# Optimization experiments

Measured on AMD Instinct MI355X. Metric: run time of the kernel, lower is better.

Reference implementation:

```python
"""Hybrid bidirectional encoder trunk: 2 layers over a 2-D token grid (row = t // GRID_W, col = t % GRID_W).

Each layer:  x += 0.5*SwiGLU(RMSNorm(x));  x += Mixer(RMSNorm(x));  x += 0.5*SwiGLU(RMSNorm(x))
  even layer Mixer: one combined projection -> [A: global GQA with qk-RMSNorm + 2-D axial rotary |
                     B: windowed (+-128) GQA with 1-D rotary and per-head sink logit] -> concat -> out proj
  odd  layer Mixer: 2-D neighbourhood attention (min(8,ROWS) x 16 clamped window, learned 2-D relative bias)
Final RMSNorm.
Input  x: (BATCH, SEQ, D_MODEL) float32.  Output: (BATCH, SEQ, D_MODEL).
"""
import jax, jax.numpy as jnp
from jax import lax
import numpy as np

D_MODEL = 1024
BATCH = 1
SEQ = 16384
DEPTH = 2

HEAD_DIM = 64
A_HEADS = 8
A_KV = 2
B_HEADS = 8
B_KV = 2
C_HEADS = 16
D_FF = 2816
GRID_W = 64
Q_BLOCK = 128
WINDOW = 128
NA_KH = 8
NA_KW = 16
ROPE_THETA = 10000.0
EPS = 1e-6
EVEN_IN = (A_HEADS + 2 * A_KV + B_HEADS + 2 * B_KV) * HEAD_DIM
EVEN_OUT = (A_HEADS + B_HEADS) * HEAD_DIM
ODD_IN = 3 * C_HEADS * HEAD_DIM
ODD_OUT = C_HEADS * HEAD_DIM
NEG_INF = -1e30


def rms_norm(x, g):
    xf = x.astype(jnp.float32)
    y = xf * lax.rsqrt(jnp.mean(xf * xf, axis=-1, keepdims=True) + EPS)
    return (y * g.astype(jnp.float32)).astype(x.dtype)


def swiglu(h, w_gate, w_up, w_down):
    return (jax.nn.silu(h @ w_gate) * (h @ w_up)) @ w_down


def rope_cos_sin(pos, dim):
    inv = ROPE_THETA ** (-jnp.arange(0, dim, 2, dtype=jnp.float32) / dim)
    ang = pos.astype(jnp.float32)[:, None] * inv[None, :]
    return jnp.cos(ang), jnp.sin(ang)


def apply_rope(x, cos, sin):
    half = x.shape[-1] // 2
    c = cos[None, :, None, :].astype(x.dtype)
    s = sin[None, :, None, :].astype(x.dtype)
    x1, x2 = x[..., :half], x[..., half:]
    return jnp.concatenate([x1 * c - x2 * s, x1 * s + x2 * c], axis=-1)


def apply_axial_rope(x, cos_r, sin_r, cos_c, sin_c):
    half = x.shape[-1] // 2
    return jnp.concatenate([apply_rope(x[..., :half], cos_r, sin_r),
                            apply_rope(x[..., half:], cos_c, sin_c)], axis=-1)


def global_gqa(q, k, v):
    bsz, s_len, h, d = q.shape
    kv = k.shape[2]
    g = h // kv
    nb = s_len // Q_BLOCK
    scale = HEAD_DIM ** -0.5
    qb = q.reshape(bsz, nb, Q_BLOCK, kv, g, d).transpose(1, 0, 2, 3, 4, 5)

    def block(qi):
        s = jnp.einsum('bqkgd,bskd->bkgqs', qi, k, preferred_element_type=jnp.float32) * scale
        p = jax.nn.softmax(s, axis=-1).astype(v.dtype)
        return jnp.einsum('bkgqs,bskd->bqkgd', p, v)

    o = lax.map(block, qb)
    return o.transpose(1, 0, 2, 3, 4, 5).reshape(bsz, s_len, h * d)


def windowed_gqa_sink(q, k, v, sink):
    bsz, s_len, h, d = q.shape
    kv = k.shape[2]
    g = h // kv
    nb = s_len // Q_BLOCK
    scale = HEAD_DIM ** -0.5
    qb = q.reshape(bsz, nb, Q_BLOCK, kv, g, d)
    pad = ((0, 0), (Q_BLOCK, Q_BLOCK), (0, 0), (0, 0))
    kb = jnp.pad(k, pad).reshape(bsz, nb + 2, Q_BLOCK, kv, d)
    vb = jnp.pad(v, pad).reshape(bsz, nb + 2, Q_BLOCK, kv, d)
    k_slab = jnp.concatenate([kb[:, :-2], kb[:, 1:-1], kb[:, 2:]], axis=2)
    v_slab = jnp.concatenate([vb[:, :-2], vb[:, 1:-1], vb[:, 2:]], axis=2)
    s = jnp.einsum('bnqkgd,bnskd->bnkgqs', qb, k_slab, preferred_element_type=jnp.float32) * scale
    blk = jnp.arange(nb)[:, None, None] * Q_BLOCK
    qpos = blk + jnp.arange(Q_BLOCK)[None, :, None]
    kpos = blk - Q_BLOCK + jnp.arange(3 * Q_BLOCK)[None, None, :]
    valid = (jnp.abs(qpos - kpos) <= WINDOW) & (kpos >= 0) & (kpos < s_len)
    s = jnp.where(valid[None, :, None, None], s, NEG_INF)
    sk = sink.astype(jnp.float32).reshape(kv, g)[None, None, :, :, None]
    m = jnp.maximum(jnp.max(s, axis=-1), sk)
    p = jnp.exp(s - m[..., None])
    denom = jnp.sum(p, axis=-1) + jnp.exp(sk - m)
    p = (p / denom[..., None]).astype(v.dtype)
    o = jnp.einsum('bnkgqs,bnskd->bnqkgd', p, v_slab)
    return o.reshape(bsz, s_len, h * d)


def neighbourhood_attention(q, k, v, rel_bias, rows):
    bsz, s_len, h, d = q.shape
    kh = min(NA_KH, rows)
    kw = NA_KW
    scale = HEAD_DIM ** -0.5
    qg = q.reshape(bsz, rows, GRID_W, h, d)
    kg = k.reshape(bsz, rows, GRID_W, h, d)
    vg = v.reshape(bsz, rows, GRID_W, h, d)
    cols = jnp.arange(GRID_W)
    col_start = jnp.clip(cols - kw // 2, 0, GRID_W - kw)
    col_idx = col_start[:, None] + jnp.arange(kw)[None, :]
    col_bias_idx = col_idx - cols[:, None] + (NA_KW - 1)

    def row_fn(args):
        q_r, r = args
        rs = jnp.clip(r - kh // 2, 0, rows - kh)
        k_rows = lax.dynamic_slice_in_dim(kg, rs, kh, axis=1)
        v_rows = lax.dynamic_slice_in_dim(vg, rs, kh, axis=1)
        k_win = k_rows[:, :, col_idx]
        v_win = v_rows[:, :, col_idx]
        row_bias_idx = rs + jnp.arange(kh) - r + (NA_KH - 1)
        bias = rel_bias[:, row_bias_idx[:, None, None], col_bias_idx[None, :, :]]
        s = jnp.einsum('bchd,bacwhd->bhcaw', q_r, k_win, preferred_element_type=jnp.float32) * scale
        s = s + bias.transpose(0, 2, 1, 3)[None].astype(jnp.float32)
        p = jax.nn.softmax(s.reshape(bsz, h, GRID_W, kh * kw), axis=-1)
        p = p.reshape(s.shape).astype(v.dtype)
        return jnp.einsum('bhcaw,bacwhd->bchd', p, v_win)

    o = lax.map(row_fn, (qg.transpose(1, 0, 2, 3, 4), jnp.arange(rows)))
    return o.transpose(1, 0, 2, 3, 4).reshape(bsz, s_len, h * d)


def even_mixer(h, w_in, q_gain, k_gain, sink, w_out, rope1, rope_axial):
    bsz, s_len, _ = h.shape
    proj = h @ w_in
    sizes = [A_HEADS * HEAD_DIM, A_KV * HEAD_DIM, A_KV * HEAD_DIM,
             B_HEADS * HEAD_DIM, B_KV * HEAD_DIM, B_KV * HEAD_DIM]
    cuts = list(np.cumsum(sizes)[:-1])
    qa, ka, va, qb, kb, vb = jnp.split(proj, cuts, axis=-1)
    hd = lambda t: t.reshape(bsz, s_len, -1, HEAD_DIM)
    qa, ka, va, qb, kb, vb = map(hd, (qa, ka, va, qb, kb, vb))
    qa = apply_axial_rope(rms_norm(qa, q_gain), *rope_axial)
    ka = apply_axial_rope(rms_norm(ka, k_gain), *rope_axial)
    oa = global_gqa(qa, ka, va)
    qb = apply_rope(qb, *rope1)
    kb = apply_rope(kb, *rope1)
    ob = windowed_gqa_sink(qb, kb, vb, sink)
    return jnp.concatenate([oa, ob], axis=-1) @ w_out


def odd_mixer(h, w_qkv, rel_bias, w_out, rows):
    bsz, s_len, _ = h.shape
    q, k, v = jnp.split(h @ w_qkv, 3, axis=-1)
    q = q.reshape(bsz, s_len, C_HEADS, HEAD_DIM)
    k = k.reshape(bsz, s_len, C_HEADS, HEAD_DIM)
    v = v.reshape(bsz, s_len, C_HEADS, HEAD_DIM)
    return neighbourhood_attention(q, k, v, rel_bias, rows) @ w_out


def setup_inputs(seed: int = 0) -> dict:
    key = jax.random.key(seed)
    ks = iter(jax.random.split(key, 32))
    f32 = jnp.float32
    n_even = (DEPTH + 1) // 2
    n_odd = DEPTH // 2

    def w(shape, fan_in):
        return jax.random.normal(next(ks), shape, f32) * (fan_in ** -0.5)

    def gain(shape):
        return 1.0 + 0.1 * jax.random.normal(next(ks), shape, f32)

    return {
        "x": jax.random.normal(next(ks), (BATCH, SEQ, D_MODEL), f32),
        "ffn1_norm": gain((DEPTH, D_MODEL)),
        "ffn1_w_gate": w((DEPTH, D_MODEL, D_FF), D_MODEL),
        "ffn1_w_up": w((DEPTH, D_MODEL, D_FF), D_MODEL),
        "ffn1_w_down": w((DEPTH, D_FF, D_MODEL), D_FF),
        "mix_norm": gain((DEPTH, D_MODEL)),
        "ffn2_norm": gain((DEPTH, D_MODEL)),
        "ffn2_w_gate": w((DEPTH, D_MODEL, D_FF), D_MODEL),
        "ffn2_w_up": w((DEPTH, D_MODEL, D_FF), D_MODEL),
        "ffn2_w_down": w((DEPTH, D_FF, D_MODEL), D_FF),
        "even_w_in": w((n_even, D_MODEL, EVEN_IN), D_MODEL),
        "a_q_norm": gain((n_even, HEAD_DIM)),
        "a_k_norm": gain((n_even, HEAD_DIM)),
        "b_sink": 0.5 * jax.random.normal(next(ks), (n_even, B_HEADS), f32),
        "even_w_out": w((n_even, EVEN_OUT, D_MODEL), EVEN_OUT),
        "odd_w_qkv": w((n_odd, D_MODEL, ODD_IN), D_MODEL),
        "c_rel_bias": 0.1 * jax.random.normal(next(ks), (n_odd, C_HEADS, 2 * NA_KH - 1, 2 * NA_KW - 1), f32),
        "odd_w_out": w((n_odd, ODD_OUT, D_MODEL), ODD_OUT),
        "final_norm": gain((D_MODEL,)),
    }


def reference(x, ffn1_norm, ffn1_w_gate, ffn1_w_up, ffn1_w_down, mix_norm,
              ffn2_norm, ffn2_w_gate, ffn2_w_up, ffn2_w_down,
              even_w_in, a_q_norm, a_k_norm, b_sink, even_w_out,
              odd_w_qkv, c_rel_bias, odd_w_out, final_norm):
    s_len = x.shape[1]
    rows = s_len // GRID_W
    pos = jnp.arange(s_len)
    rope1 = rope_cos_sin(pos, HEAD_DIM)
    cos_r, sin_r = rope_cos_sin(pos // GRID_W, HEAD_DIM // 2)
    cos_c, sin_c = rope_cos_sin(pos % GRID_W, HEAD_DIM // 2)
    rope_axial = (cos_r, sin_r, cos_c, sin_c)
    for layer in range(DEPTH):
        i = layer // 2
        h = rms_norm(x, ffn1_norm[layer])
        x = x + 0.5 * swiglu(h, ffn1_w_gate[layer], ffn1_w_up[layer], ffn1_w_down[layer])
        h = rms_norm(x, mix_norm[layer])
        if layer % 2 == 0:
            x = x + even_mixer(h, even_w_in[i], a_q_norm[i], a_k_norm[i], b_sink[i],
                               even_w_out[i], rope1, rope_axial)
        else:
            x = x + odd_mixer(h, odd_w_qkv[i], c_rel_bias[i], odd_w_out[i], rows)
        h = rms_norm(x, ffn2_norm[layer])
        x = x + 0.5 * swiglu(h, ffn2_w_gate[layer], ffn2_w_up[layer], ffn2_w_down[layer])
    return rms_norm(x, final_norm)
```

## Files before the change

### kernel.hip

```cpp
#include <hip/hip_runtime.h>
#include <hip/hip_cooperative_groups.h>
#include <hip/hip_bf16.h>
#include <cstdio>
#include <cstdint>
#include <cmath>
namespace cg = cooperative_groups;

constexpr int SEQ = 16384, DMODEL = 1024, DFF = 2816, NGU = 2 * DFF;
constexpr float RMS_EPS = 1e-6f;
constexpr float LOG2E = 1.4426950408889634f;
constexpr float QSCALE = 0.125f * 1.4426950408889634f;

namespace pg8 {
#define PG8_LAS __attribute__((address_space(3)))
typedef unsigned short bf16_t;
typedef short bf16x8 __attribute__((ext_vector_type(8)));
typedef float f32x4 __attribute__((ext_vector_type(4)));
typedef unsigned u32x4 __attribute__((ext_vector_type(4)));
#define WT_RSRC(base) __builtin_amdgcn_make_buffer_rsrc((void*)(base), 0, 0x7fffffff, 0x00020000)
#define WT_STORE16(rsrc, byteoff, v) __builtin_amdgcn_raw_buffer_store_b128((v), (rsrc), (int)(byteoff), 0, 16)
constexpr int BM = 256, BK = 64, HALF = 128, HTB = HALF * BK * 2  , STAGE_BYTES = 8 * HTB, NXCD = 8, WGM = 8;

__host__ __device__ __forceinline__ int lds_byte(int r, int c) { const int st = (r >> 4) * 2 + (c >> 5), rr = r & 15, cc = c & 31, ob = rr * 64 + cc * 2; return st * 1024 + (ob ^ (((ob >> 9) & 1) << 5)); }
__host__ __device__ __forceinline__ void stage_rc(int b, int& R, int& C) { const int st = b / 1024, sb = b % 1024, swz = sb ^ (((sb >> 9) & 1) << 5); R = (st >> 1) * 16 + swz / 64; C = (st & 1) * 32 + (swz % 64) / 2; }
__host__ __device__ __forceinline__ int perm32(int rho) { const int n = rho >> 4, i = rho & 15; return 8 * (i >> 2) + 4 * n + (i & 3); }

struct Unit { int pm, pn; };
struct Gemm { const bf16_t* A; const bf16_t* Bt; int M, N, K; };

struct StaticOrder {
    int nM, nN, nwg, G, c;
    __host__ __device__ void init(int M, int N, int G_, int c_) { nM = M / BM; nN = N / BM; nwg = nM * nN; G = G_; c = c_; }
    __host__ __device__ bool next(int i, Unit& u) const {
        const long L = (long)i * G + c; if (L >= nwg) return false;
        int wgid = (int)L; { const int q = nwg / NXCD, r = nwg % NXCD, xcd = wgid % NXCD, off = wgid / NXCD; wgid = (xcd < r ? xcd * (q + 1) : r * (q + 1) + (xcd - r) * q) + off; }
        const int nig = WGM * nN, gid = wgid / nig, fm = gid * WGM, gsz = (nM - fm) < WGM ? (nM - fm) : WGM;
        u.pm = fm + ((wgid % nig) % gsz); u.pn = (wgid % nig) / gsz; return true;
    }
    __device__ __forceinline__ void a_ready(const Unit&) const {}
    __device__ __forceinline__ void done(const Unit&) const {}
};

__device__ __forceinline__ unsigned cvt_pk_bf16(float lo, float hi) { unsigned r; asm volatile("v_cvt_pk_bf16_f32 %0, %1, %2" : "=v"(r) : "v"(lo), "v"(hi)); return r; }
typedef unsigned long long u64;
__device__ __forceinline__ float row_scale(const u64* sq, unsigned row) {
    return __builtin_amdgcn_rsqf((float)sq[row] * (1.f / (1048576.f * 1024.f)) + 1e-6f);
}
constexpr int SCALE_LDS = 131072 + 1024;
__device__ __forceinline__ float silu_mul(float g, float u) { return g * u * __builtin_amdgcn_rcpf(1.f + __builtin_amdgcn_exp2f(-1.4426950408889634f * g)); }

struct EpiGU {
    static constexpr bool PERM = true, AFTER_DRAIN = false, HAS_PRE = true;
    bf16_t* ACT; const u64* sq; u64* sqz;
    __device__ __forceinline__ void pre_first(const Unit& u, PG8_LAS unsigned char* lds, int tid) const {
        if (tid < 256) ((PG8_LAS float*)(lds + SCALE_LDS))[tid] = row_scale(sq, u.pm * BM + tid);
    }
    __device__ __forceinline__ void operator()(const f32x4 (&acc)[2][2][4][2], const Unit& u, const Unit& nx, bool has_next, int par, PG8_LAS unsigned char* lds, int tid, int wr, int wc, int fr, int fq) const {
        u64 nsq = 0; const bool ld = has_next && tid < 256; if (ld) nsq = sq[nx.pm * BM + tid];
        const PG8_LAS float* sc = (const PG8_LAS float*)(lds + SCALE_LDS) + par * 256;
        const unsigned rl0 = wr * 64 + fr, row0 = u.pm * BM + rl0, col0 = u.pn * 128 + wc * 32 + 8 * fq; const auto rs_ = WT_RSRC(ACT);
        const bool zr = (u.pn == 0) && (wc == 0) && (fq == 0);
#pragma unroll
        for (int ai = 0; ai < 2; ++ai) {
#pragma unroll
            for (int m = 0; m < 4; ++m) { const unsigned row = row0 + ai * HALF + m * 16; const float s = sc[rl0 + ai * HALF + m * 16]; if (zr) sqz[row] = 0ull;
                const f32x4 g0 = acc[ai][0][m][0] * s, g1 = acc[ai][0][m][1] * s, u0 = acc[ai][1][m][0] * s, u1 = acc[ai][1][m][1] * s;
                u32x4 w; w.x = cvt_pk_bf16(silu_mul(g0[0], u0[0]), silu_mul(g0[1], u0[1])); w.y = cvt_pk_bf16(silu_mul(g0[2], u0[2]), silu_mul(g0[3], u0[3]));
                w.z = cvt_pk_bf16(silu_mul(g1[0], u1[0]), silu_mul(g1[1], u1[1])); w.w = cvt_pk_bf16(silu_mul(g1[2], u1[2]), silu_mul(g1[3], u1[3]));
                WT_STORE16(rs_, (row * 2816u + col0) * 2u, w); }
            __builtin_amdgcn_sched_barrier(0);
        }
        if (ld) ((PG8_LAS float*)(lds + SCALE_LDS))[(par ^ 1) * 256 + tid] = __builtin_amdgcn_rsqf((float)nsq * (1.f / (1048576.f * 1024.f)) + 1e-6f);
    }
};
template <bool F32IN> struct EpiRes {
    static constexpr bool PERM = true, AFTER_DRAIN = false, HAS_PRE = false;
    const float* in_f32; bf16_t* xb; u64* sqa; float alpha;
    __device__ __forceinline__ void finish(const f32x4& v0, const f32x4& v1, unsigned off, float& ss) const {
        u32x4 w; w.x = cvt_pk_bf16(v0[0], v0[1]); w.y = cvt_pk_bf16(v0[2], v0[3]); w.z = cvt_pk_bf16(v1[0], v1[1]); w.w = cvt_pk_bf16(v1[2], v1[3]);
        WT_STORE16(WT_RSRC(xb), off * 2u, w);
        ss += ((v0[0] * v0[0] + v0[1] * v0[1]) + (v0[2] * v0[2] + v0[3] * v0[3])) + ((v1[0] * v1[0] + v1[1] * v1[1]) + (v1[2] * v1[2] + v1[3] * v1[3]));
    }
    __device__ __forceinline__ void operator()(const f32x4 (&acc)[2][2][4][2], const Unit& u, int wr, int wc, int fr, int fq) const {
        const unsigned row0 = u.pm * BM + wr * 64 + fr, col0 = u.pn * BM + wc * 32 + 8 * fq;
        if constexpr (F32IN) {
#pragma unroll
            for (int ai = 0; ai < 2; ++ai)
#pragma unroll
                for (int mp = 0; mp < 2; ++mp) {
                    f32x4 o[2][2][2];
#pragma unroll
                    for (int mm = 0; mm < 2; ++mm)
#pragma unroll
                        for (int bj = 0; bj < 2; ++bj) { const unsigned off = (row0 + ai * HALF + (2 * mp + mm) * 16) * 1024u + col0 + bj * HALF;
                            o[mm][bj][0] = *(const f32x4*)(in_f32 + off); o[mm][bj][1] = *(const f32x4*)(in_f32 + (off + 4u)); }
#pragma unroll
                    for (int mm = 0; mm < 2; ++mm) { const int m = 2 * mp + mm; const unsigned row = row0 + ai * HALF + m * 16; float ss = 0.f;
#pragma unroll
                        for (int bj = 0; bj < 2; ++bj) finish(o[mm][bj][0] + acc[ai][bj][m][0] * alpha, o[mm][bj][1] + acc[ai][bj][m][1] * alpha, row * 1024u + col0 + bj * HALF, ss);
                        ss += __shfl_xor(ss, 16); ss += __shfl_xor(ss, 32);
                        if (fq == 0) atomicAdd(sqa + row, (u64)(ss * 1048576.f)); }
                    __builtin_amdgcn_sched_barrier(0);
                }
        } else {
            u32x4 t[2][4][2];
#pragma unroll
            for (int ai = 0; ai < 2; ++ai)
#pragma unroll
                for (int m = 0; m < 4; ++m)
#pragma unroll
                    for (int bj = 0; bj < 2; ++bj) t[ai][m][bj] = *(const u32x4*)(xb + ((row0 + ai * HALF + m * 16) * 1024u + col0 + bj * HALF));
            __builtin_amdgcn_sched_barrier(0);
#pragma unroll
            for (int ai = 0; ai < 2; ++ai) {
#pragma unroll
                for (int m = 0; m < 4; ++m) { const unsigned row = row0 + ai * HALF + m * 16; float ss = 0.f;
#pragma unroll
                    for (int bj = 0; bj < 2; ++bj) { const u32x4 w0 = t[ai][m][bj];
                        const f32x4 o0 = {__builtin_bit_cast(float, w0.x << 16), __builtin_bit_cast(float, w0.x & 0xffff0000u), __builtin_bit_cast(float, w0.y << 16), __builtin_bit_cast(float, w0.y & 0xffff0000u)};
                        const f32x4 o1 = {__builtin_bit_cast(float, w0.z << 16), __builtin_bit_cast(float, w0.z & 0xffff0000u), __builtin_bit_cast(float, w0.w << 16), __builtin_bit_cast(float, w0.w & 0xffff0000u)};
                        finish(o0 + acc[ai][bj][m][0] * alpha, o1 + acc[ai][bj][m][1] * alpha, row * 1024u + col0 + bj * HALF, ss); }
                    ss += __shfl_xor(ss, 16); ss += __shfl_xor(ss, 32);
                    if (fq == 0) atomicAdd(sqa + row, (u64)(ss * 1048576.f)); }
                __builtin_amdgcn_sched_barrier(0);
            }
        }
    }
};
struct EpiNull {
    static constexpr bool PERM = true, AFTER_DRAIN = false, HAS_PRE = false;
    float* sink;
    __device__ __forceinline__ void operator()(const f32x4 (&acc)[2][2][4][2], const Unit& u, int wr, int wc, int fr, int fq) const {
        float s = 0.f;
#pragma unroll
        for (int a = 0; a < 2; ++a)
#pragma unroll
            for (int b = 0; b < 2; ++b)
#pragma unroll
                for (int m = 0; m < 4; ++m)
#pragma unroll
                    for (int n = 0; n < 2; ++n) s += acc[a][b][m][n][0] + acc[a][b][m][n][1] + acc[a][b][m][n][2] + acc[a][b][m][n][3];
        if (s == 123.456f) sink[0] = s;
    }
};
struct EpiProj {
    static constexpr bool PERM = true, AFTER_DRAIN = false, HAS_PRE = true;
    bf16_t* O; unsigned ldc; const u64* sq; u64* sqz; int qcols; float qscale;
    __device__ __forceinline__ void pre_first(const Unit& u, PG8_LAS unsigned char* lds, int tid) const {
        if (tid < 256) ((PG8_LAS float*)(lds + SCALE_LDS))[tid] = row_scale(sq, u.pm * BM + tid);
    }
    __device__ __forceinline__ void operator()(const f32x4 (&acc)[2][2][4][2], const Unit& u, const Unit& nx, bool has_next, int par, PG8_LAS unsigned char* lds, int tid, int wr, int wc, int fr, int fq) const {
        u64 nsq = 0; const bool ld = has_next && tid < 256; if (ld) nsq = sq[nx.pm * BM + tid];
        const PG8_LAS float* sc = (const PG8_LAS float*)(lds + SCALE_LDS) + par * 256;
        const unsigned rl0 = wr * 64 + fr, row0 = u.pm * BM + rl0, col0 = u.pn * BM + wc * 32 + 8 * fq; const auto rs_ = WT_RSRC(O);
        const float cs = (u.pn * BM < qcols) ? qscale : 1.f;
        const bool zr = (u.pn == 0) && (wc == 0) && (fq == 0);
#pragma unroll
        for (int ai = 0; ai < 2; ++ai) {
#pragma unroll
            for (int m = 0; m < 4; ++m) { const unsigned row = row0 + ai * HALF + m * 16; const float s = sc[rl0 + ai * HALF + m * 16] * cs; if (zr) sqz[row] = 0ull;
#pragma unroll
                for (int bj = 0; bj < 2; ++bj) { const f32x4 v0 = acc[ai][bj][m][0] * s, v1 = acc[ai][bj][m][1] * s;
                    u32x4 w; w.x = cvt_pk_bf16(v0[0], v0[1]); w.y = cvt_pk_bf16(v0[2], v0[3]); w.z = cvt_pk_bf16(v1[0], v1[1]); w.w = cvt_pk_bf16(v1[2], v1[3]);
                    WT_STORE16(rs_, (row * ldc + col0 + bj * HALF) * 2u, w); } }
            __builtin_amdgcn_sched_barrier(0);
        }
        if (ld) ((PG8_LAS float*)(lds + SCALE_LDS))[(par ^ 1) * 256 + tid] = __builtin_amdgcn_rsqf((float)nsq * (1.f / (1048576.f * 1024.f)) + 1e-6f);
    }
};
template <class Epi, class Sched, bool ALIGN_EPI = false, bool SP2 = false>
__device__ __forceinline__ void gemm_phase(PG8_LAS unsigned char* lds, Gemm g, const Sched& S, const Epi& E) {
    asm volatile("" : "+s"(g.A), "+s"(g.Bt));
    int tid = threadIdx.x; asm volatile("" : "+v"(tid));
    const int wid = __builtin_amdgcn_readfirstlane(tid >> 6), lane = tid & 63, wr = wid >> 2, wc = wid & 3, fr = lane & 15, fq = lane >> 4;
    const int K = g.K, nt = K / BK;
    unsigned voffA[2], voffB[2];
#pragma unroll
    for (int i = 0; i < 2; ++i) { int R, C; stage_rc(tid * 16 + i * 8192, R, C); const int Rb = Epi::PERM ? ((R & ~31) + perm32(R & 31)) : R;
        voffA[i] = (unsigned)(R * K + C) * 2u; voffB[i] = (unsigned)(Rb * K + C) * 2u; }
    const size_t kstep = (size_t)(BK * 2);
    const size_t hstep = (size_t)HALF * K * 2;
    const size_t tstep = 2 * hstep;
    const unsigned ldsw = (unsigned)wid * 1024u;
    const int aoff = lds_byte(wr * 64 + fr, fq * 8), boff = lds_byte(wc * 32 + fr, fq * 8);
#define PG8_SA(b, h) (((b) * 2 + (h)) * HTB)
#define PG8_SB(b, h) ((4 + (b) * 2 + (h)) * HTB)
#define PG8_STAGE(bufoff, gbase, voff) do { _Pragma("unroll") for (int _i = 0; _i < 2; ++_i) \
        __builtin_amdgcn_global_load_lds((const unsigned*)((const char*)(gbase) + (voff)[_i]), (PG8_LAS unsigned*)(lds + (bufoff) + ldsw + _i * 8192), 16, 0, 0); } while (0)
#define PG8_LDA(dst, b, h) do { _Pragma("unroll") for (int m = 0; m < 4; ++m) _Pragma("unroll") for (int k = 0; k < 2; ++k) dst[m][k] = *(const PG8_LAS bf16x8*)(lds + PG8_SA(b, h) + aoff + m * 2048 + k * 1024); } while (0)
#define PG8_LDB(dst, b, h) do { _Pragma("unroll") for (int n = 0; n < 2; ++n) _Pragma("unroll") for (int k = 0; k < 2; ++k) dst[n][k] = *(const PG8_LAS bf16x8*)(lds + PG8_SB(b, h) + boff + n * 2048 + k * 1024); } while (0)
#define PG8_MMA(ai, bj, At, Bt) do { __builtin_amdgcn_s_setprio(1); _Pragma("unroll") for (int m = 0; m < 4; ++m) _Pragma("unroll") for (int n = 0; n < 2; ++n) _Pragma("unroll") for (int k = 0; k < 2; ++k) \
        acc[ai][bj][m][n] = __builtin_amdgcn_mfma_f32_16x16x32_bf16(Bt[n][k], At[m][k], acc[ai][bj][m][n], 0, 0, 0); __builtin_amdgcn_s_setprio(0); } while (0)
#define PG8_WAIT_V(n) asm volatile("s_waitcnt vmcnt(" #n ")" ::: "memory")
#define PG8_WAIT_L(n) asm volatile("s_waitcnt lgkmcnt(" #n ")" ::: "memory")
#define PG8_BAR __builtin_amdgcn_s_barrier()
#define PG8_SCHED __builtin_amdgcn_sched_barrier(0)
    Unit cur, nxt; int ui = 0;
    if (!S.next(0, cur)) return;
    f32x4 acc[2][2][4][2];
// ... 11 lines not shown
    if constexpr (Epi::HAS_PRE) E.pre_first(cur, lds, tid);
    if constexpr (SP2) {
        PG8_STAGE(PG8_SB(0, 0), cB, voffB); PG8_STAGE(PG8_SB(0, 1), cB + hstep, voffB); PG8_STAGE(PG8_SA(0, 0), cA, voffA); PG8_STAGE(PG8_SA(0, 1), cA + hstep, voffA);
        if (wr == 1) PG8_BAR;
        PG8_WAIT_V(2); PG8_BAR;
        PG8_STAGE(PG8_SB(1, 0), cB + kstep, voffB); PG8_STAGE(PG8_SA(1, 0), cA + kstep, voffA); PG8_STAGE(PG8_SB(1, 1), cB + hstep + kstep, voffB);
        PG8_WAIT_V(6); PG8_BAR;
    } else {
        PG8_STAGE(PG8_SB(0, 0), cB, voffB); PG8_STAGE(PG8_SA(0, 0), cA, voffA); PG8_STAGE(PG8_SB(0, 1), cB + hstep, voffB); PG8_STAGE(PG8_SA(0, 1), cA + hstep, voffA);
        if (wr == 1) PG8_BAR;
        PG8_WAIT_V(4); PG8_BAR;
        PG8_STAGE(PG8_SB(1, 0), cB + kstep, voffB); PG8_STAGE(PG8_SA(1, 0), cA + kstep, voffA); PG8_STAGE(PG8_SB(1, 1), cB + hstep + kstep, voffB);
        PG8_WAIT_V(6); PG8_BAR;
    }
    for (;;) {
        const bool has_next = S.next(ui + 1, nxt);
        const char* nA = has_next ? (const char*)g.A + (size_t)nxt.pm * tstep : cA; const char* nB = has_next ? (const char*)g.Bt + (size_t)nxt.pn * tstep : cB;
        for (int t = 0; t < nt; t += 2) {
            const bool last = (t == nt - 2);
            const char* a1 = cA + (size_t)(t + 1) * kstep;
            const char* a2 = last ? nA : cA + (size_t)(t + 2) * kstep; const char* b2 = last ? nB : cB + (size_t)(t + 2) * kstep;
            const char* a3 = a2 + kstep; const char* b3 = b2 + kstep;
            if (last && has_next) S.a_ready(nxt);
            if constexpr (SP2) {
            PG8_LDB(B0, 0, 0); PG8_LDB(B1, 0, 1); PG8_SCHED; PG8_LDA(At, 0, 0); PG8_STAGE(PG8_SA(1, 1), a1 + hstep, voffA);
            PG8_WAIT_V(8); PG8_WAIT_L(0); PG8_BAR; PG8_MMA(0, 0, At, B0); PG8_MMA(0, 1, At, B1); PG8_BAR; PG8_SCHED;
            PG8_LDA(At, 0, 1); PG8_STAGE(PG8_SB(0, 0), b2, voffB); PG8_STAGE(PG8_SB(0, 1), b2 + hstep, voffB); PG8_STAGE(PG8_SA(0, 0), a2, voffA);
            PG8_WAIT_V(8); PG8_WAIT_L(0); PG8_BAR; PG8_MMA(1, 0, At, B0); PG8_MMA(1, 1, At, B1); PG8_BAR; PG8_SCHED;
            PG8_LDB(B0, 1, 0); PG8_LDB(B1, 1, 1); PG8_SCHED; PG8_LDA(At, 1, 0); PG8_STAGE(PG8_SA(0, 1), a2 + hstep, voffA);
            PG8_WAIT_V(8); PG8_WAIT_L(0); PG8_BAR; PG8_MMA(0, 0, At, B0); PG8_MMA(0, 1, At, B1); PG8_BAR; PG8_SCHED;
            PG8_LDA(At, 1, 1); PG8_STAGE(PG8_SB(1, 0), b3, voffB); PG8_STAGE(PG8_SB(1, 1), b3 + hstep, voffB); PG8_STAGE(PG8_SA(1, 0), a3, voffA);
            PG8_WAIT_V(8); PG8_WAIT_L(0); PG8_BAR; PG8_MMA(1, 0, At, B0); PG8_MMA(1, 1, At, B1); PG8_BAR; PG8_SCHED;
            } else {
            PG8_LDB(B0, 0, 0); PG8_SCHED; PG8_LDA(At, 0, 0); PG8_STAGE(PG8_SA(1, 1), a1 + hstep, voffA);
            PG8_WAIT_L(8); PG8_BAR; PG8_WAIT_L(0); PG8_MMA(0, 0, At, B0); PG8_BAR; PG8_SCHED;
            PG8_LDB(B1, 0, 1); PG8_STAGE(PG8_SB(0, 0), b2, voffB);
            PG8_BAR; PG8_WAIT_L(0); PG8_MMA(0, 1, At, B1); PG8_BAR;
            PG8_LDA(At, 0, 1); PG8_STAGE(PG8_SA(0, 0), a2, voffA);
            PG8_BAR; PG8_WAIT_L(0); PG8_MMA(1, 0, At, B0); PG8_BAR; PG8_SCHED;
            PG8_STAGE(PG8_SB(0, 1), b2 + hstep, voffB);
            PG8_WAIT_V(6); PG8_BAR; PG8_MMA(1, 1, At, B1); PG8_BAR;
            PG8_LDB(B0, 1, 0); PG8_SCHED; PG8_LDA(At, 1, 0); PG8_STAGE(PG8_SA(0, 1), a2 + hstep, voffA);
            PG8_WAIT_L(8); PG8_BAR; PG8_WAIT_L(0); PG8_MMA(0, 0, At, B0); PG8_BAR; PG8_SCHED;
            PG8_LDB(B1, 1, 1); PG8_STAGE(PG8_SB(1, 0), b3, voffB);
            PG8_BAR; PG8_WAIT_L(0); PG8_MMA(0, 1, At, B1); PG8_BAR;
            PG8_LDA(At, 1, 1); PG8_STAGE(PG8_SA(1, 0), a3, voffA);
            PG8_BAR; PG8_WAIT_L(0); PG8_MMA(1, 0, At, B0); PG8_BAR; PG8_SCHED;
            PG8_STAGE(PG8_SB(1, 1), b3 + hstep, voffB);
            PG8_WAIT_V(6); PG8_BAR; PG8_MMA(1, 1, At, B1); PG8_BAR;
            }
        }
        if constexpr (ALIGN_EPI) { if (wr == 0) PG8_BAR; }
        if constexpr (Epi::HAS_PRE) { E(acc, cur, nxt, has_next, ui & 1, lds, tid, wr, wc, fr, fq); S.done(cur); }
        else if constexpr (!Epi::AFTER_DRAIN) { E(acc, cur, wr, wc, fr, fq); S.done(cur); }
        if (!has_next) break;
#pragma unroll
        for (int a = 0; a < 2; ++a)
#pragma unroll
            for (int b = 0; b < 2; ++b)
#pragma unroll
                for (int m = 0; m < 4; ++m)
#pragma unroll
                    for (int n = 0; n < 2; ++n) acc[a][b][m][n] = (f32x4){0.f, 0.f, 0.f, 0.f};
        cur = nxt; cA = nA; cB = nB; ++ui;
        if constexpr (ALIGN_EPI) { if (wr == 1) PG8_BAR; }
    }
    PG8_WAIT_V(0);
    if constexpr (!ALIGN_EPI) { if (wr == 0) PG8_BAR; }
    PG8_BAR;
    if constexpr (Epi::AFTER_DRAIN) { E.fused(acc, cur, wr, wc, fr, fq, lds, wid, lane); S.done(cur); }
#undef PG8_SA
#undef PG8_SB
#undef PG8_STAGE
#undef PG8_LDA
#undef PG8_LDB
#undef PG8_MMA
#undef PG8_WAIT_V
#undef PG8_WAIT_L
#undef PG8_BAR
#undef PG8_SCHED
}
}
namespace attn_body {
using bf16=__hip_bfloat16;
using bf16x8=__attribute__((ext_vector_type(8)))short;
using s16x4=__attribute__((ext_vector_type(4)))short;
using f32x16=__attribute__((ext_vector_type(16)))float;
using u32x4=__attribute__((ext_vector_type(4)))unsigned;
constexpr int BATCH=2,NHEAD=16,SEQ=8192,D=64,DM=NHEAD*D;
constexpr int NW=8,QBLK=32,QB=QBLK*NW,KVBLK=64,NQB=SEQ/QB;
constexpr int ATTN_PITCH=DM, ATTN_UNIT_ROWS=QB;
__device__ __forceinline__ int crow(int r,int hi){return (r&3)+8*(r>>2)+4*hi;}
#define SBAR() __builtin_amdgcn_sched_barrier(0)
constexpr int NSLOT=3, SLOTB=8192;
constexpr int LDS_K=0, LDS_V=NSLOT*SLOTB, LDS_WS=2*NSLOT*SLOTB, LDS_OST=LDS_WS+NW*64*4, LDS_BYTES=LDS_OST+NW*4096;
constexpr float C2=0.125f*1.4426950408889634f;
__device__ __forceinline__ void glds16(const void*gsrc,unsigned lds_dst){unsigned keep;
  asm volatile("s_mov_b32 %0, m0\n\ts_mov_b32 m0, %2\n\ts_nop 0\n\tglobal_load_lds_dwordx4 %1, off\n\ts_mov_b32 m0, %0":"=&s"(keep):"v"(gsrc),"s"(lds_dst):"memory");}
__device__ __forceinline__ float max3f(float a,float b,float c){float r;asm("v_max3_f32 %0, %1, %2, %3":"=v"(r):"v"(a),"v"(b),"v"(c));return r;}
__device__ __forceinline__ float max2f(float a,float b){float r;asm("v_max_f32_e32 %0, %1, %2":"=v"(r):"v"(a),"v"(b));return r;}
__device__ __forceinline__ float fadd_s(float a,float b){float r;asm("v_add_f32_e32 %0, %1, %2":"=v"(r):"v"(a),"v"(b));return r;}
__device__ __forceinline__ float fsub_s(float a,float b){float r;asm("v_sub_f32_e32 %0, %1, %2":"=v"(r):"v"(a),"v"(b));return r;}
typedef float f32x2_t __attribute__((ext_vector_type(2))); typedef __bf16 bf16x2_t __attribute__((ext_vector_type(2)));
__device__ __forceinline__ unsigned cvtpk_s(float lo,float hi){f32x2_t v={lo,hi};bf16x2_t b=__builtin_convertvector(v,bf16x2_t);return __builtin_bit_cast(unsigned,b);}
#define WAIT_BAR(N) asm volatile("s_waitcnt vmcnt(" #N ") lgkmcnt(0)\n\ts_barrier":::"memory")

// ... 366 lines not shown
    if (threadIdx.x == 0) {
        unsigned* bar = b.bar;
        __builtin_amdgcn_s_waitcnt(0);
        unsigned nloc = b.st[0], nx = b.st[1];
        if (nloc == 0u) { xcd_barrier_complete(bar, b.x, nloc, nx); b.st[0] = nloc; b.st[1] = nx; }
        const unsigned old = xb_add(&bar[XB_XSUB(b.x)], 1u);
        const unsigned gen = old / nloc;
        if (old + 1u == (gen + 1u) * nloc) {
            __builtin_amdgcn_fence(__ATOMIC_RELEASE, "agent");
            asm volatile("s_waitcnt vmcnt(0)" ::: "memory");
            const unsigned og = xb_add(&bar[XB_TOP], 1u);
            const unsigned tg = og / nx;
            if (og + 1u == (tg + 1u) * nx) xb_add(&bar[XB_TOPGEN], 1u);
            else XB_SPIN(xb_ld(&bar[XB_TOPGEN]) == tg, bar);
            __builtin_amdgcn_fence(__ATOMIC_ACQUIRE, "agent");
            xb_add(&bar[XB_XGEN(b.x)], 1u);
            asm volatile("s_waitcnt vmcnt(0)" ::: "memory");
        } else {
            XB_SPIN(xb_ld(&bar[XB_XGEN(b.x)]) == gen, bar);
            __builtin_amdgcn_fence(__ATOMIC_ACQUIRE, "agent");
            asm volatile("s_waitcnt vmcnt(0)" ::: "memory");
        }
    }
    __syncthreads();
}

constexpr size_t WS_BAR = WS_PART + 512 * 1024;
__global__ void __launch_bounds__(NWAVES * 64, 2) fwd_megakernel(Args args) {
    extern __shared__ __attribute__((aligned(16))) unsigned char lds[];
    cg::grid_group grid = cg::this_grid();
    LAS unsigned char* ldsl = (LAS unsigned char*)lds;
#define FRESH() int tid = threadIdx.x; asm volatile("" : "+v"(tid)); int G = gridDim.x, bx = blockIdx.x; asm volatile("" : "+s"(G), "+s"(bx)); \
    const int lane = tid & 63, wave = __builtin_amdgcn_readfirstlane(tid >> 6); const int gw = bx * NWAVES + wave, NGW = G * NWAVES; (void)lane; (void)gw; (void)NGW;
    LAS u64* PT = (LAS u64*)(ldsl + 131072);
    if (threadIdx.x == 0) {
#pragma unroll
        for (int i = 0; i < 19; ++i) PT[i] = (u64)args.in[i];
        PT[19] = (u64)args.out; PT[20] = (u64)args.ws;
        ((volatile LAS unsigned*)(ldsl + 131072 + 256))[0] = 0u; ((volatile LAS unsigned*)(ldsl + 131072 + 256))[1] = 0u;
    }
    __syncthreads();
    int par = 0;
#define P_IN(i) ((const float*)(const GAS float*)ldptr(PT, (i)))
#define P_OUT ((float*)(GAS float*)ldptr(PT, 19))
#define P_WSB(off) ((bf16*)(GAS bf16*)(ldptr(PT, 20) + (off)))
#define P_SUMQ ((u64*)(GAS u64*)(ldptr(PT, 20) + WS_PART))

#ifndef NO_P0
    {
        FRESH();
        bf16* XB = P_WSB(WS_XB); u64* SUMQ = P_SUMQ;
        for (int rep = 0; rep < REP_P0; ++rep) {
        conv_weights(PT, ldsl, 0x0003u, gw, NGW, wave, lane);
        if (bx == 0) { unsigned* bw = (unsigned*)(GAS unsigned*)(ldptr(PT, 20) + WS_BAR); for (int i = tid; i < XCD_BAR_WORDS; i += NWAVES * 64) bw[i] = 0u; }
        const float* x = P_IN(0); const auto xrs = __builtin_amdgcn_make_buffer_rsrc((void*)XB, 0, 0x7fffffff, 0x00020000);
        for (int m0 = gw; m0 < SEQ; m0 += 2 * NGW) {
            f32x4 v[2][4]; float s[2];
#pragma unroll
            for (int q = 0; q < 2; ++q) { const int m = m0 + q * NGW; const GAS f32x4* xr = (const GAS f32x4*)(x + (size_t)(m < SEQ ? m : m0) * DMODEL) + lane;
#pragma unroll
                for (int j = 0; j < 4; ++j) v[q][j] = xr[64 * j]; }
#pragma unroll
            for (int q = 0; q < 2; ++q) { const int m = m0 + q * NGW; s[q] = 0.f;
#pragma unroll
                for (int j = 0; j < 4; ++j) s[q] += (v[q][j].x * v[q][j].x + v[q][j].y * v[q][j].y) + (v[q][j].z * v[q][j].z + v[q][j].w * v[q][j].w);
                s[q] = wave_sum(s[q]);
                if (m < SEQ) {
#pragma unroll
                    for (int j = 0; j < 4; ++j) { typedef unsigned v2u __attribute__((ext_vector_type(2))); const v2u w2 = {pk2(v[q][j].x, v[q][j].y), pk2(v[q][j].z, v[q][j].w)};
                        __builtin_amdgcn_raw_buffer_store_b64(w2, xrs, (int)(((unsigned)m * DMODEL + 256u * j + 4u * lane) * 2u), 0, 16); }
                    if (lane == 0) { SUMQ[m] = (unsigned long long)(s[q] * 1048576.f); SUMQ[SEQ + m] = 0ull; }
                } }
        }
        }
    }
    grid.sync();
    { XcdBarrier b0 = xcd_barrier_post((unsigned*)(GAS unsigned*)(ldptr(PT, 20) + WS_BAR), (volatile LAS unsigned*)(ldsl + 131072 + 256)); (void)b0; }
#define GRID_BAR() do { XcdBarrier b_; b_.bar = (unsigned*)(GAS unsigned*)(ldptr(PT, 20) + WS_BAR); b_.x = xb_xcc_id(); b_.st = (volatile LAS unsigned*)(ldsl + 131072 + 256); xcd_barrier(b_); } while (0)
#endif

#pragma unroll 1
    for (int L = 0; L < 2; ++L) {
#pragma unroll 1
        for (int h2 = 0; h2 < 2; ++h2) {
            const int f = 2 * L + h2;
#ifndef NO_GU
            {
                FRESH();
                u64* SUMQ = P_SUMQ; pg8::Gemm g{P_WSB(WS_XB), P_WSB(WS_WGU) + (size_t)f * NGU * DMODEL, SEQ, NGU, DMODEL}; pg8::StaticOrder S; S.init(SEQ, NGU, G, bx);
                pg8::EpiGU E{P_WSB(WS_U), SUMQ + par * SEQ, SUMQ + (par ^ 1) * SEQ};
                for (int rep = 0; rep < ((f == 0) ? REP_GU : 1); ++rep)
                pg8::gemm_phase<pg8::EpiGU, pg8::StaticOrder, true, true>(ldsl, g, S, E);
                { const unsigned cm = (f == 0) ? 0x301Cu : (f == 1) ? 0x02C0u : (f == 2) ? 0xCC00u : 0u; if (cm) conv_in_tail(PT, ldsl, cm, (SEQ / 256) * (NGU / 256), G, bx, wave, lane); }
            }
#endif
            GRID_BAR();
#ifndef NO_DOWN
            {
                FRESH();
                u64* SUMQ = P_SUMQ; pg8::Gemm g{P_WSB(WS_U), P_WSB(WS_WD) + (size_t)f * DMODEL * DFF, SEQ, DMODEL, DFF}; pg8::StaticOrder S; S.init(SEQ, DMODEL, G, bx);
                if (f == 0) { pg8::EpiRes<true> E{P_IN(0), P_WSB(WS_XB), SUMQ + (par ^ 1) * SEQ, 0.5f}; pg8::gemm_phase<pg8::EpiRes<true>, pg8::StaticOrder, true, true>(ldsl, g, S, E); }
                else { pg8::EpiRes<false> E{nullptr, P_WSB(WS_XB), SUMQ + (par ^ 1) * SEQ, 0.5f}; pg8::gemm_phase<pg8::EpiRes<false>, pg8::StaticOrder, true, true>(ldsl, g, S, E); }
                par ^= 1;
            }
#endif
            GRID_BAR();
            if (h2 == 1) continue;
            const int NPROJ = (L == 0) ? 1536 : 3072;
#ifndef NO_PROJ
            {
                FRESH();
                u64* SUMQ = P_SUMQ; pg8::Gemm g{P_WSB(WS_XB), (L == 0) ? P_WSB(WS_WIN) : P_WSB(WS_WQKV), SEQ, NPROJ, DMODEL}; pg8::StaticOrder S; S.init(SEQ, NPROJ, G, bx);
                pg8::EpiProj E{P_WSB(WS_PROJ), (unsigned)NPROJ, SUMQ + par * SEQ, SUMQ + (par ^ 1) * SEQ, (L == 0) ? 0 : 1024, QSCALE};
                for (int rep = 0; rep < REP_PROJ; ++rep)
                pg8::gemm_phase<pg8::EpiProj, pg8::StaticOrder, true, true>(ldsl, g, S, E);
                if (L == 0) conv_in_tail(PT, ldsl, 0x0120u, (SEQ / 256) * (1536 / 256), G, bx, wave, lane);
            }
#endif
            GRID_BAR();
            if (L == 0) {
#ifndef NO_POST
                {
                FRESH();
                const int seg = lane & 7, ts = lane >> 3;
                const float* pq = P_IN(11); const float* pk = P_IN(12); bf16* PROJ = P_WSB(WS_PROJ);
                float i32[8], i64[8], gq[8], gk[8];
#pragma unroll
                for (int j = 0; j < 8; ++j) {
                    i32[j] = (float)::exp2(-(double)(8 * (seg & 1) + j) * (2.0 / 32.0) * 13.287712379549449);
                    i64[j] = (float)::exp2(-(double)(8 * (seg & 3) + j) * (2.0 / 64.0) * 13.287712379549449);
                    gq[j] = pq[8 * seg + j]; gk[j] = pk[8 * seg + j]; }
                const auto prs = __builtin_amdgcn_make_buffer_rsrc((void*)PROJ, 0, 0x7fffffff, 0x00020000);
                for (int grp = gw; grp < SEQ / 8; grp += NGW) {
                    const int tok = grp * 8 + ts;
                    GAS v4u* row = (GAS v4u*)(PROJ + (size_t)tok * 1536) + seg;
                    v4u ra[10], rb[10];
#pragma unroll
                    for (int i = 0; i < 10; ++i) { ra[i] = row[8 * i]; rb[i] = row[96 + 8 * i]; }
                    float ca[8], sa[8], cb[8], sb[8];
                    const float pa = (float)((seg < 4) ? (tok >> 6) : (tok & 63)), pb = (float)tok;
#pragma unroll
                    for (int j = 0; j < 8; ++j) { cs_of(pa * i32[j], ca[j], sa[j]); cs_of(pb * i64[j], cb[j], sb[j]); }
#pragma unroll
                    for (int i = 0; i < 10; ++i) {
                        {
                            float v[8]; const v4u w = ra[i];
                            v[0] = __builtin_bit_cast(float, w.x << 16); v[1] = __builtin_bit_cast(float, w.x & 0xffff0000u); v[2] = __builtin_bit_cast(float, w.y << 16); v[3] = __builtin_bit_cast(float, w.y & 0xffff0000u);
                            v[4] = __builtin_bit_cast(float, w.z << 16); v[5] = __builtin_bit_cast(float, w.z & 0xffff0000u); v[6] = __builtin_bit_cast(float, w.w << 16); v[7] = __builtin_bit_cast(float, w.w & 0xffff0000u);
                            float ss = ((v[0] * v[0] + v[1] * v[1]) + (v[2] * v[2] + v[3] * v[3])) + ((v[4] * v[4] + v[5] * v[5]) + (v[6] * v[6] + v[7] * v[7]));
                            ss += __shfl_xor(ss, 1); ss += __shfl_xor(ss, 2); ss += __shfl_xor(ss, 4);
                            const float rs = __builtin_amdgcn_rsqf(ss * (1.f / 64.f) + RMS_EPS) * ((i < 8) ? QSCALE : 1.f);
                            float o[8];
#pragma unroll
                            for (int j = 0; j < 8; ++j) { const float nv = v[j] * rs * ((i < 8) ? gq[j] : gk[j]); const float pr = __shfl_xor(nv, 2);
                                o[j] = (seg & 2) ? (pr * sa[j] + nv * ca[j]) : (nv * ca[j] - pr * sa[j]); }
                            v4u r; r.x = pk2(o[0], o[1]); r.y = pk2(o[2], o[3]); r.z = pk2(o[4], o[5]); r.w = pk2(o[6], o[7]);
                            __builtin_amdgcn_raw_buffer_store_b128(r, prs, (int)(((unsigned)tok * 1536u + 64u * i + 8u * seg) * 2u), 0, 16);
                        }
// ... 21 lines not shown
                    if ((u_) < 512) { kc_ = 512 + kvh_ * 64; vc_ = 640 + kvh_ * 64; t0_ = 0; } else { kc_ = 1280 + kvh_ * 64; vc_ = 1408 + kvh_ * 64; t0_ = min(max(qb_ * 4 - 2, 0), 248); } }
                bool pre = false;
                for (int u = bx; u < 1024; u += G) {
                    const int uu = u & 511, h = uu & 7, qb = uu >> 3;
                    int kc, vc, t0; EVEN_KV(u, kc, vc, t0)
                    const int un = u + G; int nkc = 0, nvc = 0, nt0 = 0; const bool hn = un < 1024; if (hn) EVEN_KV(un, nkc, nvc, nt0)
                    const attn_body::bf16* nK = hn ? P + nkc : nullptr; const attn_body::bf16* nV = hn ? P + nvc : nullptr;
                    if (u < 512) attn_body::attn_unit<0, 8>(P + h * 64, P + kc, P + vc, O + h * 64, 1536, qb * 256, 0, 256, 0.f, nullptr, false, pre, false, nK, nV, nt0, (char*)lds);
                    else attn_body::attn_unit<1, 8>(P + 768 + h * 64, P + kc, P + vc, O + 512 + h * 64, 1536, qb * 256, t0, 8, P_IN(13)[h] * LOG2E, nullptr, false, pre, false, nK, nV, nt0, (char*)lds);
                    pre = hn;
                }
#ifdef PROBE_B2
                for (int u = bx + 512; u < 1024; u += G) {
                    const int uu = u & 511, h = uu & 7, qb = uu >> 3; int kc, vc, t0; EVEN_KV(u, kc, vc, t0)
                    attn_body::attn_unit<1, 8>(P + 768 + h * 64, P + kc, P + vc, O + 512 + h * 64, 1536, qb * 256, t0, 8, P_IN(13)[h] * LOG2E, nullptr, false, false, false, nullptr, nullptr, 0, (char*)lds);
                }
#endif
#undef EVEN_KV
                }
            } else {
                FRESH();
                int hb = -1;
#ifdef PROBE_NA24
                for (int u = bx; u < 1024; u += G) {
                    const int h = u & 15, qb = u >> 4; const int t0 = min(max(qb * 4 - 4, 0), 232);
                    const attn_body::bf16* P = (const attn_body::bf16*)P_WSB(WS_PROJ); attn_body::bf16* O = (attn_body::bf16*)P_WSB(WS_O);
                    attn_body::attn_unit<2, 8>(P + h * 64, P + 1024 + h * 64, P + 2048 + h * 64, O + h * 64, 3072, qb * 256, t0, 24, 0.f, P_IN(16) + h * 465, h != hb, false, false, nullptr, nullptr, 0, (char*)lds); hb = h;
                }
#endif
                {
                const attn_body::bf16* P = (const attn_body::bf16*)P_WSB(WS_PROJ); attn_body::bf16* O = (attn_body::bf16*)P_WSB(WS_O);
                bool pre = false;
                for (int u = bx; u < 1024; u += G) {
                    const int h = u & 15, qb = u >> 4; const int t0 = min(max(qb * 4 - 4, 0), 244);
                    const int un = u + G; const bool hn = un < 1024; const int nh = un & 15, nqb = un >> 4, nt0 = min(max(nqb * 4 - 4, 0), 244);
                    attn_body::attn_unit<2, 8>(P + h * 64, P + 1024 + h * 64, P + 2048 + h * 64, O + h * 64, 3072, qb * 256, t0, 12, 0.f, P_IN(16) + h * 465, h != hb, pre, pre,
                                               hn ? P + 1024 + nh * 64 : nullptr, hn ? P + 2048 + nh * 64 : nullptr, nt0, (char*)lds); hb = h;
                    pre = hn;
                }
                }
            }
            GRID_BAR();
#ifndef NO_OUT
            {
                FRESH();
                u64* SUMQ = P_SUMQ; float* OUT = P_OUT; pg8::Gemm g{P_WSB(WS_O), (L == 0) ? P_WSB(WS_WOE) : P_WSB(WS_WOO), SEQ, DMODEL, DMODEL}; pg8::StaticOrder S; S.init(SEQ, DMODEL, G, bx);
                pg8::EpiRes<false> E{nullptr, P_WSB(WS_XB), SUMQ + (par ^ 1) * SEQ, 1.0f}; par ^= 1;
                pg8::gemm_phase<pg8::EpiRes<false>, pg8::StaticOrder, true, true>(ldsl, g, S, E);
            }
#endif
            GRID_BAR();
        }
    }
    {
        FRESH();
        const float* fg = P_IN(18); u64* SUMQ = P_SUMQ; float* OUT = P_OUT; const bf16* XB = P_WSB(WS_XB);
        f32x4 gv[4];
#pragma unroll
        for (int j = 0; j < 2; ++j) { gv[2 * j] = ((const GAS f32x4*)fg)[128 * j + 2 * lane]; gv[2 * j + 1] = ((const GAS f32x4*)fg)[128 * j + 2 * lane + 1]; }
        for (int m0 = gw; m0 < SEQ; m0 += 4 * NGW) {
            v4u w[4][2]; float sc[4];
#pragma unroll
            for (int q = 0; q < 4; ++q) { const int m = (m0 + q * NGW < SEQ) ? m0 + q * NGW : m0; sc[q] = pg8::row_scale(SUMQ + par * SEQ, m);
                const GAS v4u* xr = (const GAS v4u*)(XB + (size_t)m * DMODEL) + lane; w[q][0] = xr[0]; w[q][1] = xr[64]; }
#pragma unroll
            for (int q = 0; q < 4; ++q) { const int m = m0 + q * NGW; if (m < SEQ) {
                GAS f32x4* orow = (GAS f32x4*)(OUT + (size_t)m * DMODEL);
#pragma unroll
                for (int j = 0; j < 2; ++j) { const v4u ww = w[q][j];
                    const f32x4 a = {__builtin_bit_cast(float, ww.x << 16), __builtin_bit_cast(float, ww.x & 0xffff0000u), __builtin_bit_cast(float, ww.y << 16), __builtin_bit_cast(float, ww.y & 0xffff0000u)};
                    const f32x4 b = {__builtin_bit_cast(float, ww.z << 16), __builtin_bit_cast(float, ww.z & 0xffff0000u), __builtin_bit_cast(float, ww.w << 16), __builtin_bit_cast(float, ww.w & 0xffff0000u)};
                    orow[128 * j + 2 * lane] = a * sc[q] * gv[2 * j]; orow[128 * j + 2 * lane + 1] = b * sc[q] * gv[2 * j + 1]; } } }
        }
    }
}

extern "C" void kernel_launch(void* const* d_in, const int* in_sizes, int n_in, void* d_out, int out_size, void* d_ws, size_t ws_size, hipStream_t stream) {
    static int grid = 0;
    if (grid == 0) {
        if (n_in != 19 || out_size != SEQ * DMODEL || ws_size < WS_END) { fprintf(stderr, "kernel_launch: unexpected shapes (n_in %d, out %d, ws %zu < %zu)\n", n_in, out_size, ws_size, (size_t)WS_END); grid = -1; return; }
        int dev = 0, cus = 0, per_cu = 0;
        (void)hipGetDevice(&dev);
        (void)hipDeviceGetAttribute(&cus, hipDeviceAttributeMultiprocessorCount, dev);
        if (hipFuncSetAttribute((const void*)fwd_megakernel, hipFuncAttributeMaxDynamicSharedMemorySize, LDS_BYTES) != hipSuccess) { fprintf(stderr, "kernel_launch: hipFuncSetAttribute failed\n"); grid = -1; return; }
        if (hipOccupancyMaxActiveBlocksPerMultiprocessor(&per_cu, (const void*)fwd_megakernel, NWAVES * 64, LDS_BYTES) != hipSuccess || per_cu < 1) { fprintf(stderr, "kernel_launch: occupancy query failed (%d)\n", per_cu); (void)hipGetLastError(); per_cu = 1; }
        grid = cus * per_cu;
        fprintf(stderr, "kernel_launch: %d CUs x %d = grid %d\n", cus, per_cu, grid);
    }
    if (grid < 0) return;
    Args a{};
    for (int i = 0; i < 19; ++i) a.in[i] = (const float*)d_in[i];
    a.out = (float*)d_out; a.ws = (unsigned char*)d_ws;
    void* kargs[] = {&a};
    hipError_t e = hipLaunchCooperativeKernel((const void*)fwd_megakernel, dim3(grid), dim3(NWAVES * 64), kargs, LDS_BYTES, stream);
    if (e != hipSuccess) fprintf(stderr, "kernel_launch: cooperative launch failed: %s (grid %d)\n", hipGetErrorString(e), grid);
}
```

Before: 1.951 ms.

## Fuse final RMSNorm into last FFN down-projection epilogue with per-row-block counters

The last down-projection GEMM now uses a new epilogue that adds the residual, accumulates row sum-of-squares, then waits on a per-row-block atomic counter until all four column tiles of that row block have contributed. It then writes the normalized fp32 output directly, so the final grid barrier and the separate final RMSNorm pass that re-read the bf16 residual are removed. Counter words are zeroed alongside the existing barrier words. This adds a spin-wait that assumes all column tiles of a row block are resident or scheduled concurrently, which risks stalls or deadlock-like timeouts depending on the static tile order.

```diff
diff --git a/kernel.hip b/kernel.hip
--- a/kernel.hip
+++ b/kernel.hip
@@ -50,7 +50,7 @@
 __device__ __forceinline__ float silu_mul(float g, float u) { return g * u * __builtin_amdgcn_rcpf(1.f + __builtin_amdgcn_exp2f(-1.4426950408889634f * g)); }
 
 struct EpiGU {
-    static constexpr bool PERM = true, AFTER_DRAIN = false, HAS_PRE = true;
+    static constexpr bool PERM = true, AFTER_DRAIN = false, HAS_PRE = true, IS_FINAL = false;
     bf16_t* ACT; const u64* sq; u64* sqz;
     __device__ __forceinline__ void pre_first(const Unit& u, PG8_LAS unsigned char* lds, int tid) const {
         if (tid < 256) ((PG8_LAS float*)(lds + SCALE_LDS))[tid] = row_scale(sq, u.pm * BM + tid);
@@ -74,7 +74,7 @@
     }
 };
 template <bool F32IN> struct EpiRes {
-    static constexpr bool PERM = true, AFTER_DRAIN = false, HAS_PRE = false;
+    static constexpr bool PERM = true, AFTER_DRAIN = false, HAS_PRE = false, IS_FINAL = false;
     const float* in_f32; bf16_t* xb; u64* sqa; float alpha;
     __device__ __forceinline__ void finish(const f32x4& v0, const f32x4& v1, unsigned off, float& ss) const {
         u32x4 w; w.x = cvt_pk_bf16(v0[0], v0[1]); w.y = cvt_pk_bf16(v0[2], v0[3]); w.z = cvt_pk_bf16(v1[0], v1[1]); w.w = cvt_pk_bf16(v1[2], v1[3]);
@@ -127,8 +127,61 @@
         }
     }
 };
+struct EpiFinal {
+    static constexpr bool PERM = true, AFTER_DRAIN = false, HAS_PRE = false, IS_FINAL = true;
+    const bf16_t* xb; float* out; u64* sqa; unsigned* cnt; const float* gain; float alpha;
+    __device__ __forceinline__ void fin(f32x4 (&acc)[2][2][4][2], const Unit& u, int tid, int wr, int wc, int fr, int fq) const {
+        const unsigned row0 = u.pm * BM + wr * 64 + fr, col0 = u.pn * BM + wc * 32 + 8 * fq;
+        {
+            u32x4 t[2][4][2];
+#pragma unroll
+            for (int ai = 0; ai < 2; ++ai)
+#pragma unroll
+                for (int m = 0; m < 4; ++m)
+#pragma unroll
+                    for (int bj = 0; bj < 2; ++bj) t[ai][m][bj] = *(const u32x4*)(xb + ((row0 + ai * HALF + m * 16) * 1024u + col0 + bj * HALF));
+            __builtin_amdgcn_sched_barrier(0);
+#pragma unroll
+            for (int ai = 0; ai < 2; ++ai)
+#pragma unroll
+                for (int m = 0; m < 4; ++m) { const unsigned row = row0 + ai * HALF + m * 16; float ss = 0.f;
+#pragma unroll
+                    for (int bj = 0; bj < 2; ++bj) { const u32x4 w0 = t[ai][m][bj];
+                        const f32x4 o0 = {__builtin_bit_cast(float, w0.x << 16), __builtin_bit_cast(float, w0.x & 0xffff0000u), __builtin_bit_cast(float, w0.y << 16), __builtin_bit_cast(float, w0.y & 0xffff0000u)};
+                        const f32x4 o1 = {__builtin_bit_cast(float, w0.z << 16), __builtin_bit_cast(float, w0.z & 0xffff0000u), __builtin_bit_cast(float, w0.w << 16), __builtin_bit_cast(float, w0.w & 0xffff0000u)};
+                        const f32x4 v0 = o0 + acc[ai][bj][m][0] * alpha, v1 = o1 + acc[ai][bj][m][1] * alpha;
+                        acc[ai][bj][m][0] = v0; acc[ai][bj][m][1] = v1;
+                        ss += ((v0[0] * v0[0] + v0[1] * v0[1]) + (v0[2] * v0[2] + v0[3] * v0[3])) + ((v1[0] * v1[0] + v1[1] * v1[1]) + (v1[2] * v1[2] + v1[3] * v1[3])); }
+                    ss += __shfl_xor(ss, 16); ss += __shfl_xor(ss, 32);
+                    if (fq == 0) atomicAdd(sqa + row, (u64)(ss * 1048576.f)); }
+        }
+        asm volatile("s_waitcnt vmcnt(0)" ::: "memory");
+        __builtin_amdgcn_s_barrier();
+        unsigned* cw = cnt + 64 * u.pm;
+        if (tid == 0) (void)__hip_atomic_fetch_add(cw, 1u, __ATOMIC_RELAXED, __HIP_MEMORY_SCOPE_AGENT);
+        if (tid < 64) {
+            unsigned sp = 0;
+            while ((unsigned)__builtin_amdgcn_readfirstlane(__hip_atomic_load(cw, __ATOMIC_RELAXED, __HIP_MEMORY_SCOPE_AGENT)) < 4u) { __builtin_amdgcn_s_sleep(1); if (++sp > (1u << 20)) break; }
+            __builtin_amdgcn_fence(__ATOMIC_ACQUIRE, "agent");
+            asm volatile("s_waitcnt vmcnt(0)" ::: "memory");
+        }
+        asm volatile("" ::: "memory"); __builtin_amdgcn_s_barrier(); asm volatile("" ::: "memory");
+        f32x4 gv[2][2];
+#pragma unroll
+        for (int bj = 0; bj < 2; ++bj) { gv[bj][0] = *(const f32x4*)(gain + col0 + bj * HALF); gv[bj][1] = *(const f32x4*)(gain + col0 + bj * HALF + 4); }
+#pragma unroll
+        for (int ai = 0; ai < 2; ++ai)
+#pragma unroll
+            for (int m = 0; m < 4; ++m) { const unsigned row = row0 + ai * HALF + m * 16;
+                const u64 tot = __hip_atomic_load(sqa + row, __ATOMIC_RELAXED, __HIP_MEMORY_SCOPE_AGENT);
+                const float sc = __builtin_amdgcn_rsqf((float)tot * (1.f / (1048576.f * 1024.f)) + 1e-6f);
+#pragma unroll
+                for (int bj = 0; bj < 2; ++bj) { const unsigned off = row * 1024u + col0 + bj * HALF;
+                    *(f32x4*)(out + off) = acc[ai][bj][m][0] * sc * gv[bj][0]; *(f32x4*)(out + (off + 4u)) = acc[ai][bj][m][1] * sc * gv[bj][1]; } }
+    }
+};
 struct EpiNull {
-    static constexpr bool PERM = true, AFTER_DRAIN = false, HAS_PRE = false;
+    static constexpr bool PERM = true, AFTER_DRAIN = false, HAS_PRE = false, IS_FINAL = false;
     float* sink;
     __device__ __forceinline__ void operator()(const f32x4 (&acc)[2][2][4][2], const Unit& u, int wr, int wc, int fr, int fq) const {
         float s = 0.f;
@@ -144,7 +197,7 @@
     }
 };
 struct EpiProj {
-    static constexpr bool PERM = true, AFTER_DRAIN = false, HAS_PRE = true;
+    static constexpr bool PERM = true, AFTER_DRAIN = false, HAS_PRE = true, IS_FINAL = false;
     bf16_t* O; unsigned ldc; const u64* sq; u64* sqz; int qcols; float qscale;
     __device__ __forceinline__ void pre_first(const Unit& u, PG8_LAS unsigned char* lds, int tid) const {
         if (tid < 256) ((PG8_LAS float*)(lds + SCALE_LDS))[tid] = row_scale(sq, u.pm * BM + tid);
@@ -262,6 +315,7 @@
         }
         if constexpr (ALIGN_EPI) { if (wr == 0) PG8_BAR; }
         if constexpr (Epi::HAS_PRE) { E(acc, cur, nxt, has_next, ui & 1, lds, tid, wr, wc, fr, fq); S.done(cur); }
+        else if constexpr (Epi::IS_FINAL) { E.fin(acc, cur, tid, wr, wc, fr, fq); S.done(cur); }
         else if constexpr (!Epi::AFTER_DRAIN) { E(acc, cur, wr, wc, fr, fq); S.done(cur); }
         if (!has_next) break;
 #pragma unroll
@@ -734,7 +788,7 @@
         bf16* XB = P_WSB(WS_XB); u64* SUMQ = P_SUMQ;
         for (int rep = 0; rep < REP_P0; ++rep) {
         conv_weights(PT, ldsl, 0x0003u, gw, NGW, wave, lane);
-        if (bx == 0) { unsigned* bw = (unsigned*)(GAS unsigned*)(ldptr(PT, 20) + WS_BAR); for (int i = tid; i < XCD_BAR_WORDS; i += NWAVES * 64) bw[i] = 0u; }
+        if (bx == 0) { unsigned* bw = (unsigned*)(GAS unsigned*)(ldptr(PT, 20) + WS_BAR); for (int i = tid; i < XCD_BAR_WORDS + 64 * 64; i += NWAVES * 64) bw[i] = 0u; }
         const float* x = P_IN(0); const auto xrs = __builtin_amdgcn_make_buffer_rsrc((void*)XB, 0, 0x7fffffff, 0x00020000);
         for (int m0 = gw; m0 < SEQ; m0 += 2 * NGW) {
             f32x4 v[2][4]; float s[2];
@@ -782,10 +836,13 @@
                 FRESH();
                 u64* SUMQ = P_SUMQ; pg8::Gemm g{P_WSB(WS_U), P_WSB(WS_WD) + (size_t)f * DMODEL * DFF, SEQ, DMODEL, DFF}; pg8::StaticOrder S; S.init(SEQ, DMODEL, G, bx);
                 if (f == 0) { pg8::EpiRes<true> E{P_IN(0), P_WSB(WS_XB), SUMQ + (par ^ 1) * SEQ, 0.5f}; pg8::gemm_phase<pg8::EpiRes<true>, pg8::StaticOrder, true, true>(ldsl, g, S, E); }
+                else if (f == 3) { pg8::EpiFinal E{P_WSB(WS_XB), P_OUT, SUMQ + (par ^ 1) * SEQ, (unsigned*)(GAS unsigned*)(ldptr(PT, 20) + WS_BAR) + XCD_BAR_WORDS, P_IN(18), 0.5f};
+                    pg8::gemm_phase<pg8::EpiFinal, pg8::StaticOrder, true, true>(ldsl, g, S, E); }
                 else { pg8::EpiRes<false> E{nullptr, P_WSB(WS_XB), SUMQ + (par ^ 1) * SEQ, 0.5f}; pg8::gemm_phase<pg8::EpiRes<false>, pg8::StaticOrder, true, true>(ldsl, g, S, E); }
                 par ^= 1;
             }
 #endif
+            if (f == 3) break;
             GRID_BAR();
             if (h2 == 1) continue;
             const int NPROJ = (L == 0) ? 1536 : 3072;
@@ -913,27 +970,6 @@
             GRID_BAR();
         }
     }
-    {
-        FRESH();
-        const float* fg = P_IN(18); u64* SUMQ = P_SUMQ; float* OUT = P_OUT; const bf16* XB = P_WSB(WS_XB);
-        f32x4 gv[4];
-#pragma unroll
-        for (int j = 0; j < 2; ++j) { gv[2 * j] = ((const GAS f32x4*)fg)[128 * j + 2 * lane]; gv[2 * j + 1] = ((const GAS f32x4*)fg)[128 * j + 2 * lane + 1]; }
-        for (int m0 = gw; m0 < SEQ; m0 += 4 * NGW) {
-            v4u w[4][2]; float sc[4];
-#pragma unroll
-            for (int q = 0; q < 4; ++q) { const int m = (m0 + q * NGW < SEQ) ? m0 + q * NGW : m0; sc[q] = pg8::row_scale(SUMQ + par * SEQ, m);
-                const GAS v4u* xr = (const GAS v4u*)(XB + (size_t)m * DMODEL) + lane; w[q][0] = xr[0]; w[q][1] = xr[64]; }
-#pragma unroll
-            for (int q = 0; q < 4; ++q) { const int m = m0 + q * NGW; if (m < SEQ) {
-                GAS f32x4* orow = (GAS f32x4*)(OUT + (size_t)m * DMODEL);
-#pragma unroll
-                for (int j = 0; j < 2; ++j) { const v4u ww = w[q][j];
-                    const f32x4 a = {__builtin_bit_cast(float, ww.x << 16), __builtin_bit_cast(float, ww.x & 0xffff0000u), __builtin_bit_cast(float, ww.y << 16), __builtin_bit_cast(float, ww.y & 0xffff0000u)};
-                    const f32x4 b = {__builtin_bit_cast(float, ww.z << 16), __builtin_bit_cast(float, ww.z & 0xffff0000u), __builtin_bit_cast(float, ww.w << 16), __builtin_bit_cast(float, ww.w & 0xffff0000u)};
-                    orow[128 * j + 2 * lane] = a * sc[q] * gv[2 * j]; orow[128 * j + 2 * lane + 1] = b * sc[q] * gv[2 * j + 1]; } } }
-        }
-    }
 }
 
 extern "C" void kernel_launch(void* const* d_in, const int* in_sizes, int n_in, void* d_out, int out_size, void* d_ws, size_t ws_size, hipStream_t stream) {
```

New measurement: 1.939 ms. Within noise of the previous version (-0.6%).
